# Optimization experiments

Measured on AMD Instinct MI355X. Metric: run time of the kernel, lower is better.

Reference implementation:

```python
import math
import jax, jax.numpy as jnp
from jax import lax
import numpy as np

D_MODEL = 1024
BATCH = 2
SEQ = 8192
DEPTH = 2

HEAD_DIM = 64
MIX_WIDTH = D_MODEL
N_MIXERS = 4
HEADS_PER_MIXER = MIX_WIDTH // (N_MIXERS * HEAD_DIM)
GROUP_WIDTH = HEADS_PER_MIXER * HEAD_DIM
N_HEADS_TOTAL = N_MIXERS * HEADS_PER_MIXER
QUERY_BLOCK = 128
NUM_BUCKETS = 32
REL_MAX_DIST = 2048
DILATED_CONFIGS = ((128, 1), (512, 4), (2048, 16))
SWA_WINDOW = 128
SWA_KV_HEADS = HEADS_PER_MIXER // 2
DIFF_QK_DIM = HEAD_DIM // 2
CMP_LEN = 32
CMP_STRIDE = 16
CMP_HIDDEN = 256
SLC_BLOCK = 64
SLC_TOPK = 16
NSA_WINDOW = 512
NSA_BRANCHES = 3
RMS_EPS = 1e-6
NEG_INF = -1e30
FORCE_SELECT = 1e9
TINY = 1e-30
PROJ_SIZES = (
    GROUP_WIDTH, GROUP_WIDTH, GROUP_WIDTH,
    GROUP_WIDTH, SWA_KV_HEADS * HEAD_DIM, SWA_KV_HEADS * HEAD_DIM,
    GROUP_WIDTH, GROUP_WIDTH, GROUP_WIDTH,
    GROUP_WIDTH, HEAD_DIM, HEAD_DIM, HEAD_DIM, HEAD_DIM, HEAD_DIM, HEAD_DIM,
    HEADS_PER_MIXER * NSA_BRANCHES,
    MIX_WIDTH,
)
PROJ_WIDTH = sum(PROJ_SIZES)


def rms_norm(t, g):
    tf = t.astype(jnp.float32)
    y = tf * lax.rsqrt(jnp.mean(tf * tf, axis=-1, keepdims=True) + RMS_EPS) * g.astype(jnp.float32)
    return y.astype(t.dtype)


def t5_bucket(dist):
    n = jnp.maximum(dist, 0)
    max_exact = NUM_BUCKETS // 2
    nf = jnp.maximum(n, 1).astype(jnp.float32)
    large = max_exact + (jnp.log(nf / max_exact) / math.log(REL_MAX_DIST / max_exact)
                         * (NUM_BUCKETS - max_exact)).astype(jnp.int32)
    large = jnp.minimum(large, NUM_BUCKETS - 1)
    return jnp.where(n < max_exact, n, large)


def rel_bias(dist, table_h):
    return jnp.take(table_h, t5_bucket(dist), axis=0).astype(jnp.float32)


def masked_probs(s, valid, sink=None):
    s = jnp.where(valid, s, NEG_INF)
    m = jnp.max(s, axis=-1, keepdims=True)
    if sink is not None:
        m = jnp.maximum(m, sink)
    p = jnp.exp(s - m) * valid
    den = jnp.sum(p, axis=-1, keepdims=True)
    if sink is not None:
        den = den + jnp.exp(sink - m)
    return p, m, den


def banded_attention(q, k, v, table_h, max_dist, dist_scale=1, sink=None):
    bt, nh, seq_len, dh = q.shape
    n_prev = -(-max_dist // QUERY_BLOCK)
    nb = -(-seq_len // QUERY_BLOCK)
    pad = nb * QUERY_BLOCK - seq_len
    pad_seq = lambda t: jnp.pad(t, ((0, 0), (0, 0), (0, pad), (0, 0))).reshape(bt, nh, nb, QUERY_BLOCK, dh)
    qb = pad_seq(q)
    front = ((0, 0), (0, 0), (n_prev, 0), (0, 0), (0, 0))
    kbp = jnp.pad(pad_seq(k), front)
    vbp = jnp.pad(pad_seq(v), front)
    kk = jnp.concatenate([kbp[:, :, i:i + nb] for i in range(n_prev + 1)], axis=3)
    vv = jnp.concatenate([vbp[:, :, i:i + nb] for i in range(n_prev + 1)], axis=3)
    s = jnp.einsum('bhnqd,bhnkd->bhnqk', qb, kk).astype(jnp.float32) * (dh ** -0.5)
    qi = jnp.arange(QUERY_BLOCK)
    kj = jnp.arange((n_prev + 1) * QUERY_BLOCK) - n_prev * QUERY_BLOCK
    dist = qi[:, None] - kj[None, :]
    kpos = jnp.arange(nb)[:, None] * QUERY_BLOCK + kj[None, :]
    valid = ((dist >= 0) & (dist <= max_dist))[None] & (kpos >= 0)[:, None, :]
    s = s + rel_bias(dist * dist_scale, table_h).transpose(2, 0, 1)[:, None]
    if sink is not None:
        sink = sink.astype(jnp.float32).reshape(-1, 1, 1, 1)
    p, m, den = masked_probs(s, valid, sink)
    o = jnp.einsum('bhnqk,bhnkd->bhnqd', p, vv.astype(jnp.float32)) / den
    lse = (m + jnp.log(den))[..., 0]
    o = o.reshape(bt, nh, nb * QUERY_BLOCK, dh)[:, :, :seq_len]
    lse = lse.reshape(bt, nh, nb * QUERY_BLOCK)[:, :, :seq_len]
    return o.astype(q.dtype), lse


def dilated_attention(q, k, v, table_h):
    b, nh, s, dh = q.shape
    outs, lses = [], []
    for window, rate in DILATED_CONFIGS:
        fold = lambda t: t.reshape(b, nh, s // rate, rate, dh).transpose(0, 3, 1, 2, 4).reshape(b * rate, nh, s // rate, dh)
        o, lse = banded_attention(fold(q), fold(k), fold(v), table_h, window // rate, dist_scale=rate)
        outs.append(o.reshape(b, rate, nh, s // rate, dh).transpose(0, 2, 3, 1, 4).reshape(b, nh, s, dh).astype(jnp.float32))
        lses.append(lse.reshape(b, rate, nh, s // rate).transpose(0, 2, 3, 1).reshape(b, nh, s))
    wts = jax.nn.softmax(jnp.stack(lses, axis=0), axis=0)
    return jnp.sum(wts[..., None] * jnp.stack(outs, axis=0), axis=0).astype(q.dtype)


def diff_attention(q, k, v, lam, table_h):
    b, nh, s, _, dq = q.shape
    dv = v.shape[-1]
    kpos = jnp.arange(s)
    vf = v.astype(jnp.float32)
    lam = lam.astype(jnp.float32)

    def block(n):
        qb = lax.dynamic_slice_in_dim(q, n * QUERY_BLOCK, QUERY_BLOCK, axis=2)
        sc = jnp.einsum('bhqcd,bhkcd->bhcqk', qb, k).astype(jnp.float32) * (dq ** -0.5)
        qpos = n * QUERY_BLOCK + jnp.arange(QUERY_BLOCK)
        dist = qpos[:, None] - kpos[None, :]
        sc = sc + rel_bias(dist, table_h).transpose(2, 0, 1)[:, None]
        p, _, den = masked_probs(sc, dist >= 0)
        p = p / den
        a = p[:, :, 0] - lam * p[:, :, 1]
        return jnp.einsum('bhqk,bhkd->bhqd', a, vf)

    o = lax.map(block, jnp.arange(s // QUERY_BLOCK))
    return o.transpose(1, 2, 0, 3, 4).reshape(b, nh, s, dv)


def compress(t, pos, w1, b1, w2, b2):
    b, s, dh = t.shape
    chunks = t.reshape(b, s // CMP_STRIDE, CMP_STRIDE, dh)
    blocks = jnp.concatenate([chunks[:, :-1], chunks[:, 1:]], axis=2) + pos
    blocks = blocks.reshape(b, blocks.shape[1], CMP_LEN * dh)
    return jax.nn.gelu(blocks @ w1 + b1) @ w2 + b2


def nsa_attention(q, k_c, v_c, k_s, v_s, k_w, v_w, gates, cmp_pos, cmp_w1, cmp_b1, cmp_w2, cmp_b2, k_gains, table_h):
    b, nh, s, dh = q.shape
    scale = dh ** -0.5
    kc = rms_norm(compress(k_c, cmp_pos[0], cmp_w1[0], cmp_b1[0], cmp_w2[0], cmp_b2[0]), k_gains[0])
    vc = compress(v_c, cmp_pos[1], cmp_w1[1], cmp_b1[1], cmp_w2[1], cmp_b2[1]).astype(jnp.float32)
    n_cmp = kc.shape[1]
    cmp_end = jnp.arange(n_cmp) * CMP_STRIDE + CMP_LEN - 1
    n_blk = s // SLC_BLOCK
    n_sel = min(SLC_TOPK, n_blk)
    blk_ids = jnp.arange(n_blk)
    overlap = ((cmp_end[:, None] - CMP_LEN + 1 < (blk_ids[None, :] + 1) * SLC_BLOCK)
               & (cmp_end[:, None] >= blk_ids[None, :] * SLC_BLOCK)).astype(jnp.float32)
    ks_blocks = rms_norm(k_s, k_gains[1]).reshape(b, n_blk, SLC_BLOCK, dh)
    vs_blocks = v_s.reshape(b, n_blk, SLC_BLOCK, dh)
    b_idx = jnp.arange(b)[:, None, None]

    def chunk(n):
        qb = lax.dynamic_slice_in_dim(q, n * QUERY_BLOCK, QUERY_BLOCK, axis=2)
        qpos = n * QUERY_BLOCK + jnp.arange(QUERY_BLOCK)
        cdist = qpos[:, None] - cmp_end[None, :]
        sc = jnp.einsum('bhqd,bcd->bhqc', qb, kc).astype(jnp.float32) * scale
        sc = sc + rel_bias(cdist, table_h).transpose(2, 0, 1)
        p, _, den = masked_probs(sc, cdist >= 0)
        p = p / jnp.maximum(den, TINY)
        o_cmp = jnp.einsum('bhqc,bcd->bhqd', p, vc)
        imp = jnp.einsum('bhqc,cj->bqj', p, overlap)
        cur = qpos // SLC_BLOCK
        forced = (blk_ids == 0) | (blk_ids == cur[:, None]) | (blk_ids == cur[:, None] - 1)
        imp = jnp.where(forced, FORCE_SELECT, jnp.where(blk_ids <= cur[:, None], imp, NEG_INF))
        _, idx = lax.top_k(imp, n_sel)
        ks = ks_blocks[b_idx, idx].reshape(b, QUERY_BLOCK, n_sel * SLC_BLOCK, dh)
        vs = vs_blocks[b_idx, idx].reshape(b, QUERY_BLOCK, n_sel * SLC_BLOCK, dh)
        kpos = (idx[..., None] * SLC_BLOCK + jnp.arange(SLC_BLOCK)).reshape(b, QUERY_BLOCK, n_sel * SLC_BLOCK)
        sdist = qpos[None, :, None] - kpos
        ss = jnp.einsum('bhqd,bqkd->bhqk', qb, ks).astype(jnp.float32) * scale
        ss = ss + jnp.moveaxis(rel_bias(sdist, table_h), -1, 1)
        p2, _, den2 = masked_probs(ss, (sdist >= 0)[:, None])
        o_slc = jnp.einsum('bhqk,bqkd->bhqd', p2, vs.astype(jnp.float32)) / den2
        return o_cmp, o_slc

    o_cmp, o_slc = lax.map(chunk, jnp.arange(s // QUERY_BLOCK))
    unblock = lambda o: o.transpose(1, 2, 0, 3, 4).reshape(b, nh, s, dh)
    kw = jnp.repeat(rms_norm(k_w, k_gains[2])[:, None], nh, axis=1)
    vw = jnp.repeat(v_w[:, None], nh, axis=1)
    o_win, _ = banded_attention(q, kw, vw, table_h, NSA_WINDOW - 1)
    g = jax.nn.sigmoid(gates.astype(jnp.float32))
    o = g[..., 0:1] * unblock(o_cmp) + g[..., 1:2] * unblock(o_slc) + g[..., 2:3] * o_win.astype(jnp.float32)
    return o.astype(q.dtype)


def setup_inputs(seed: int = 0) -> dict:
    key = jax.random.key(seed)
    ks = jax.random.split(key, 15)
    nrm = lambda k, shape, sc: sc * jax.random.normal(k, shape, jnp.float32)
    return {
        'x': nrm(ks[0], (BATCH, SEQ, D_MODEL), 1.0),
        'rel_bias_table': nrm(ks[1], (NUM_BUCKETS, N_HEADS_TOTAL), 0.5),
        'norm_w': 1.0 + nrm(ks[2], (DEPTH, D_MODEL), 0.02),
        'w_in': nrm(ks[3], (DEPTH, D_MODEL, PROJ_WIDTH), D_MODEL ** -0.5),
        'w_out': nrm(ks[4], (DEPTH, MIX_WIDTH, D_MODEL), MIX_WIDTH ** -0.5),
        'qk_gain': 1.0 + nrm(ks[5], (DEPTH, 8, HEAD_DIM), 0.02),
        'qk_gain_diff': 1.0 + nrm(ks[6], (DEPTH, 2, DIFF_QK_DIM), 0.02),
        'attn_sinks': nrm(ks[7], (DEPTH, HEADS_PER_MIXER), 1.0),
        'diff_lambda': nrm(ks[8], (DEPTH, 4, DIFF_QK_DIM), 0.1),
        'diff_subln': 1.0 + nrm(ks[9], (DEPTH, HEAD_DIM), 0.02),
        'cmp_pos': nrm(ks[10], (DEPTH, 2, CMP_LEN, HEAD_DIM), 0.02),
        'cmp_w1': nrm(ks[11], (DEPTH, 2, CMP_LEN * HEAD_DIM, CMP_HIDDEN), (CMP_LEN * HEAD_DIM) ** -0.5),
        'cmp_b1': nrm(ks[12], (DEPTH, 2, CMP_HIDDEN), 0.02),
        'cmp_w2': nrm(ks[13], (DEPTH, 2, CMP_HIDDEN, HEAD_DIM), CMP_HIDDEN ** -0.5),
        'cmp_b2': nrm(ks[14], (DEPTH, 2, HEAD_DIM), 0.02),
    }


def reference(x, rel_bias_table, norm_w, w_in, w_out, qk_gain, qk_gain_diff, attn_sinks, diff_lambda,
              diff_subln, cmp_pos, cmp_w1, cmp_b1, cmp_w2, cmp_b2):
    b, s, _ = x.shape
    split_points = np.cumsum(PROJ_SIZES)[:-1]
    tables = [rel_bias_table[:, m * HEADS_PER_MIXER:(m + 1) * HEADS_PER_MIXER] for m in range(N_MIXERS)]
# ... rest of the reference not shown
```

## Files before the change

### kernel.hip

```cpp
#include <hip/hip_runtime.h>
#include <stdint.h>
#include <math.h>

typedef unsigned short bf16_t;
__device__ __forceinline__ float bf2f(bf16_t v) { return __uint_as_float((unsigned)v << 16); }
__device__ __forceinline__ bf16_t f2bf(float f) { unsigned u = __float_as_uint(f); return (bf16_t)((u + 0x7fffu + ((u >> 16) & 1u)) >> 16); }

constexpr int NB = 2, S = 8192, DM = 1024, MROWS = NB * S, PW = 3724, HP = 3840;
constexpr int C_AQ = 0, C_AK = 256, C_AV = 512, C_BQ = 768, C_BK = 1024, C_BV = 1152, C_CQ = 1280, C_CK = 1536, C_CV = 1792,
              C_DQ = 2048, C_KC = 2304, C_VC = 2368, C_KS = 2432, C_VS = 2496, C_KW = 2560, C_VW = 2624, C_GT = 2688, C_SILU = 2816;
constexpr float EPS = 1e-6f;
__device__ __forceinline__ int opq(int v) { asm volatile("" : "+v"(v)); return v; }

__device__ __forceinline__ int t5_bucket(int n) {
    if (n < 16) return n < 0 ? 0 : n;
    int b = 16;
    b += (n >= 22); b += (n >= 30); b += (n >= 40); b += (n >= 54); b += (n >= 73); b += (n >= 99); b += (n >= 134); b += (n >= 182);
    b += (n >= 246); b += (n >= 332); b += (n >= 450); b += (n >= 609); b += (n >= 825); b += (n >= 1117); b += (n >= 1513);
    return b;
}

__device__ __forceinline__ void k_rmsnorm(const int wave, const int lane, const float* __restrict__ x, const float* __restrict__ g, bf16_t* __restrict__ xn) {
    if (wave >= MROWS) return;
    const float4* xr = (const float4*)(x + (size_t)wave * DM);
// ... 164 lines not shown
            PG8_WAIT_L(8); PG8_BAR; PG8_WAIT_L(0); PG8_MMA(0, 0, At, B0); PG8_BAR; PG8_SCHED;
            PG8_LDB(B1, 1, 1); PG8_STAGE(PG8_SB(1, 0), b3, voffB);
            PG8_BAR; PG8_WAIT_L(0); PG8_MMA(0, 1, At, B1); PG8_BAR;
            PG8_LDA(At, 1, 1); PG8_STAGE(PG8_SA(1, 0), a3, voffA);
            PG8_BAR; PG8_WAIT_L(0); PG8_MMA(1, 0, At, B0); PG8_BAR; PG8_SCHED;
            PG8_STAGE(PG8_SB(1, 1), b3 + hstep, voffB);
            PG8_WAIT_V(6); PG8_BAR; PG8_MMA(1, 1, At, B1); PG8_BAR;
            }
        }
        if constexpr (ALIGN_EPI) { if (wr == 0) PG8_BAR; }
        if constexpr (!Epi::AFTER_DRAIN) { E(acc, cur, wr, wc, fr, fq); S.done(cur); }
        if (!has_next) break;
#pragma unroll
        for (int a = 0; a < 2; ++a)
#pragma unroll
            for (int b = 0; b < 2; ++b)
#pragma unroll
                for (int m = 0; m < 4; ++m)
#pragma unroll
                    for (int n = 0; n < 2; ++n) acc[a][b][m][n] = (f32x4){0.f, 0.f, 0.f, 0.f};
        cur = nxt; cA = nA; cB = nB; ++ui;
        if constexpr (ALIGN_EPI) { if (wr == 1) PG8_BAR; }
    }
    PG8_WAIT_V(0);
    if constexpr (!ALIGN_EPI) { if (wr == 0) PG8_BAR; }
    PG8_BAR;
    if constexpr (Epi::AFTER_DRAIN) { E.fused(acc, cur, wr, wc, fr, fq, lds, wid, lane); S.done(cur); }
#undef PG8_SA
#undef PG8_SB
#undef PG8_STAGE
#undef PG8_LDA
#undef PG8_LDB
#undef PG8_MMA
#undef PG8_WAIT_V
#undef PG8_WAIT_L
#undef PG8_BAR
#undef PG8_SCHED
}
}

namespace pg8 {
struct EpiProj {
    static constexpr bool PERM = true, AFTER_DRAIN = false;
    bf16_t* H; const float* g; const float* gd;
    const float* rowss;
    __device__ __forceinline__ void operator()(const f32x4 (&acc)[2][2][4][2], const Unit& u, int wr, int wc, int fr, int fq) const {
        const int pn = u.pn;
        int mode = 0; const float* gain = nullptr;
        const float qs = (pn == 0 || pn == 3 || pn == 8) ? 0.125f * 1.4426950408889634f : (pn == 5 ? 0.17677669529663687f * 1.4426950408889634f : 1.f);
        if (pn == 0) { mode = 1; gain = g; } else if (pn == 1) { mode = 1; gain = g + 64; } else if (pn == 3) { mode = 1; gain = g + 128; }
        else if (pn == 4) { if (wc < 2) { mode = 1; gain = g + 192; } }
        else if (pn == 5) { mode = 2; gain = gd; } else if (pn == 6) { mode = 2; gain = gd + 32; }
        else if (pn == 8) { mode = 1; gain = g + 256; }
        else if (pn == 9) { if (wc == 2) { mode = 1; gain = g + 384; } }
        else if (pn == 10) { if (wc == 0) { mode = 1; gain = g + 448; } else if (wc == 2) mode = 4; }
        else if (pn >= 11) mode = 3;
        f32x4 gv[2][2];
#pragma unroll
        for (int bj = 0; bj < 2; ++bj)
#pragma unroll
            for (int n = 0; n < 2; ++n) gv[bj][n] = (f32x4){1.f, 1.f, 1.f, 1.f};
        if (mode == 1) {
#pragma unroll
            for (int bj = 0; bj < 2; ++bj)
#pragma unroll
                for (int n = 0; n < 2; ++n) gv[bj][n] = *(const f32x4*)(gain + 32 * bj + 8 * fq + 4 * n);
        } else if (mode == 2) {
#pragma unroll
            for (int bj = 0; bj < 2; ++bj)
#pragma unroll
                for (int n = 0; n < 2; ++n) gv[bj][n] = *(const f32x4*)(gain + 8 * fq + 4 * n);
        }
        const int col0 = pn * BM + 64 * wc + 8 * fq;
#pragma unroll
        for (int ai = 0; ai < 2; ++ai)
#pragma unroll
            for (int m = 0; m < 4; ++m) {
                const int row = u.pm * BM + ai * HALF + wr * 64 + m * 16 + fr;
                f32x4 v[2][2];
                const float rsc = rowss ? rsqrtf((float)((const unsigned long long*)rowss)[row] * (1.f / (1048576.f * 1024.f)) + 1e-6f) : 1.f;
#pragma unroll
                for (int bj = 0; bj < 2; ++bj)
#pragma unroll
                    for (int n = 0; n < 2; ++n) v[bj][n] = acc[ai][bj][m][n] * rsc;
                if (mode == 1 || mode == 2) {
                    float s0 = 0.f, s1 = 0.f;
#pragma unroll
                    for (int n = 0; n < 2; ++n) {
                        s0 += v[0][n][0] * v[0][n][0] + v[0][n][1] * v[0][n][1] + v[0][n][2] * v[0][n][2] + v[0][n][3] * v[0][n][3];
                        s1 += v[1][n][0] * v[1][n][0] + v[1][n][1] * v[1][n][1] + v[1][n][2] * v[1][n][2] + v[1][n][3] * v[1][n][3];
                    }
                    s0 += __shfl_xor(s0, 16); s0 += __shfl_xor(s0, 32);
                    s1 += __shfl_xor(s1, 16); s1 += __shfl_xor(s1, 32);
                    float r0, r1;
                    if (mode == 1) { r0 = r1 = rsqrtf((s0 + s1) * (1.f / 64.f) + 1e-6f) * qs; }
                    else { r0 = rsqrtf(s0 * (1.f / 32.f) + 1e-6f) * qs; r1 = rsqrtf(s1 * (1.f / 32.f) + 1e-6f) * qs; }
#pragma unroll
                    for (int n = 0; n < 2; ++n) { v[0][n] = v[0][n] * r0 * gv[0][n]; v[1][n] = v[1][n] * r1 * gv[1][n]; }
                } else if (mode == 3) {
#pragma unroll
                    for (int bj = 0; bj < 2; ++bj)
#pragma unroll
                        for (int n = 0; n < 2; ++n)
#pragma unroll
                            for (int e = 0; e < 4; ++e) { const float x = v[bj][n][e]; v[bj][n][e] = x * __builtin_amdgcn_rcpf(1.f + __expf(-x)); }
                } else if (mode == 4) {
#pragma unroll
                    for (int bj = 0; bj < 2; ++bj)
#pragma unroll
                        for (int n = 0; n < 2; ++n)
#pragma unroll
                            for (int e = 0; e < 4; ++e) { const float x = v[bj][n][e]; v[bj][n][e] = __builtin_amdgcn_rcpf(1.f + __expf(-x)); }
                }
                bf16_t* rowp = H + (size_t)row * 3840 + col0;
#pragma unroll
                for (int bj = 0; bj < 2; ++bj) {
                    u32x4 w; w.x = cvt_pk_bf16(v[bj][0][0], v[bj][0][1]); w.y = cvt_pk_bf16(v[bj][0][2], v[bj][0][3]);
                    w.z = cvt_pk_bf16(v[bj][1][0], v[bj][1][1]); w.w = cvt_pk_bf16(v[bj][1][2], v[bj][1][3]);
                    *(u32x4*)(rowp + 32 * bj) = w;
                }
            }
    }
};
struct EpiOut {
    static constexpr bool PERM = false, AFTER_DRAIN = false;
    const float* xprev; float* out;
    PG8_LAS float* exch;
    bf16_t* xn; const float* gnext; float* rowss;
    __device__ __forceinline__ void operator()(const f32x4 (&acc)[2][2][4][2], const Unit& u, int wr, int wc, int fr, int fq) const {
        const int col0 = u.pn * BM + wc * 32 + 4 * fq;
        f32x4 gn[2][2];
#pragma unroll
        for (int bj = 0; bj < 2; ++bj)
#pragma unroll
            for (int n = 0; n < 2; ++n) gn[bj][n] = xn ? *(const f32x4*)(gnext + col0 + bj * HALF + n * 16) : (f32x4){0.f, 0.f, 0.f, 0.f};
#pragma unroll
        for (int ai = 0; ai < 2; ++ai)
#pragma unroll
            for (int m = 0; m < 4; ++m) {
                const int row = u.pm * BM + ai * HALF + wr * 64 + m * 16 + fr;
                const size_t off = (size_t)row * 1024 + col0;
                float ss = 0.f;
#pragma unroll
                for (int bj = 0; bj < 2; ++bj)
#pragma unroll
                    for (int n = 0; n < 2; ++n) {
                        const f32x4 b = *(const f32x4*)(xprev + off + bj * HALF + n * 16);
                        const f32x4 v = b + acc[ai][bj][m][n];
                        *(f32x4*)(out + off + bj * HALF + n * 16) = v;
                        if (xn) {
                            ss += (v[0] * v[0] + v[1] * v[1]) + (v[2] * v[2] + v[3] * v[3]);
                            const f32x4 w = v * gn[bj][n];
                            uint2 o; o.x = cvt_pk_bf16(w[0], w[1]); o.y = cvt_pk_bf16(w[2], w[3]);
                            *(uint2*)(xn + off + bj * HALF + n * 16) = o;
                        }
                    }
                if (xn) {
                    ss += __shfl_xor(ss, 16); ss += __shfl_xor(ss, 32);
                    if (fq == 0) exch[(ai * HALF + wr * 64 + m * 16 + fr) * 4 + wc] = ss;
                }
            }
        if (xn) {
            asm volatile("s_waitcnt lgkmcnt(0)" ::: "memory"); __builtin_amdgcn_s_barrier(); asm volatile("" ::: "memory");
            if (wc == 0) {
                const int lane = fq * 16 + fr;
#pragma unroll
                for (int k = 0; k < 2; ++k) {
                    const int rl = k * HALF + wr * 64 + lane;
                    const f32x4 p = *(const PG8_LAS f32x4*)(exch + rl * 4);
                    const float tot = (p[0] + p[1]) + (p[2] + p[3]);
                    atomicAdd((unsigned long long*)rowss + (u.pm * BM + rl), (unsigned long long)(tot * 1048576.f + 0.5f));
                }
            }
        }
    }
};
}

template <int MODE>
__device__ __forceinline__ void p0_transpose_item(const float* __restrict__ W, bf16_t* __restrict__ WT, LAS float* scr, int item, int lane, int KR = 1024, int NC = 1024) {
    const int NSRC = MODE == 0 ? 3724 : NC, NG = MODE == 0 ? 120 : NC / 32;
    const int kb = item / NG, nb = item % NG, k0 = 64 * kb, hc0 = 32 * nb;
    const int hc = hc0 + (lane & 31);
    int src = hc;
    if (MODE == 0) src = hc < 2700 ? hc : (hc < 2816 ? -1 : hc - 116);
#pragma unroll 8
    for (int i = 0; i < 32; ++i) { const int kk = 2 * i + (lane >> 5); scr[kk * 33 + (lane & 31)] = src >= 0 ? W[(size_t)(k0 + kk) * NSRC + src] : 0.f; }
    asm volatile("s_waitcnt lgkmcnt(0)" ::: "memory");
    const int c = lane & 7;
#pragma unroll
    for (int j = 0; j < 4; ++j) {
        const int n = (lane >> 3) + 8 * j; const LAS float* s = scr + (8 * c) * 33 + n;
        const int hcn = hc0 + n;
        int drow = hcn;
        if (MODE == 0) drow = (hcn & ~255) + ((hcn >> 5) & 1) * 128 + ((hcn >> 6) & 3) * 32 + (hcn & 31);
        uint4 o; o.x = (unsigned)f2bf(s[0]) | ((unsigned)f2bf(s[33]) << 16); o.y = (unsigned)f2bf(s[66]) | ((unsigned)f2bf(s[99]) << 16);
        o.z = (unsigned)f2bf(s[132]) | ((unsigned)f2bf(s[165]) << 16); o.w = (unsigned)f2bf(s[198]) | ((unsigned)f2bf(s[231]) << 16);
        if (MODE == 2) { const int k = k0 + 8 * c; *(uint4*)(WT + ((size_t)((((drow >> 5) * 8 + (k >> 8)) * 16 + ((k >> 4) & 15)) * 64 + ((k >> 3) & 1) * 32 + (drow & 31))) * 8) = o; }
        else *(uint4*)(WT + (size_t)drow * KR + k0 + 8 * c) = o;
    }
    asm volatile("s_waitcnt lgkmcnt(0)" ::: "memory");
}

namespace att {
typedef short bf16x8 __attribute__((ext_vector_type(8)));
typedef short v4i16 __attribute__((ext_vector_type(4)));
typedef float f32x16 __attribute__((ext_vector_type(16)));
typedef float f32x2_t __attribute__((ext_vector_type(2)));
typedef __bf16 bf16x2_t __attribute__((ext_vector_type(2)));
typedef unsigned u32x4 __attribute__((ext_vector_type(4)));
typedef float f32x4 __attribute__((ext_vector_type(4)));
__device__ __forceinline__ unsigned cvtpk(float lo, float hi) { f32x2_t v = {lo, hi}; bf16x2_t b = __builtin_convertvector(v, bf16x2_t); return __builtin_bit_cast(unsigned, b); }
__device__ __forceinline__ int crow(int r, int h) { return (r & 3) + 8 * (r >> 2) + 4 * h; }
constexpr float LOG2E = 1.4426950408889634f;
constexpr int L_KV = 0, KVB = 16384  , L_TAB = 32768  , L_WSCR = 83968  , L_IMP = 92160  , L_Q = 124928, L_SEL = 125184  , L_SB = 126464  ;

struct StageRegs { u32x4 k, v; };
__device__ __forceinline__ void stage_load(StageRegs& sr, const bf16_t* kp, const bf16_t* vp, bool valid, int ch) {
    sr.k = (u32x4){0u, 0u, 0u, 0u}; sr.v = sr.k;
    if (valid) { sr.k = *(const u32x4*)(kp + ch * 8); sr.v = *(const u32x4*)(vp + ch * 8); }
}
__device__ __forceinline__ void stage_write(LAS unsigned char* buf, const StageRegs& sr, int row, int ch) {
    *(LAS u32x4*)(buf + row * 128 + ((ch ^ (row & 7)) << 4)) = sr.k;
    *(LAS u32x4*)(buf + 8192 + (ch >> 2) * 4096 + row * 64 + (ch & 3) * 16) = sr.v;
}
__device__ __forceinline__ f32x16 load_tab16(const LAS float* tbl, int TSP, int jb) {
    const int sh = jb & 3; const LAS float* tp = tbl + sh * TSP + (jb - sh);
    const f32x4 t0 = *(const LAS f32x4*)(tp), t1 = *(const LAS f32x4*)(tp + 8), t2 = *(const LAS f32x4*)(tp + 16), t3 = *(const LAS f32x4*)(tp + 24);
    return (f32x16){t0[0], t0[1], t0[2], t0[3], t1[0], t1[1], t1[2], t1[3], t2[0], t2[1], t2[2], t2[3], t3[0], t3[1], t3[2], t3[3]};
}
__device__ __forceinline__ float exp_sum16(f32x16& acc) {
    float sa = 0.f, sb = 0.f;
#pragma unroll
    for (int r = 0; r < 16; r += 2) {
        acc[r] = __builtin_amdgcn_exp2f(acc[r]); acc[r + 1] = __builtin_amdgcn_exp2f(acc[r + 1]);
        sa += acc[r]; asm volatile("" : "+v"(sa)); sb += acc[r + 1]; asm volatile("" : "+v"(sb));
    }
    return sa + sb;
}
__device__ __forceinline__ f32x16 splat16(float v) { return (f32x16){v, v, v, v, v, v, v, v, v, v, v, v, v, v, v, v}; }
template <int S0, int S1>
__device__ __forceinline__ void qk_sub(f32x16& acc, const LAS unsigned char* buf, int sub, const bf16x8* qf, int lane) {
    const int key = 32 * sub + (lane & 31), h = lane >> 5;
    bf16x8 kf[S1 - S0];
#pragma unroll
    for (int s = S0; s < S1; ++s) kf[s - S0] = *(const LAS bf16x8*)(buf + key * 128 + (((2 * s + h) ^ (key & 7)) << 4));
    __builtin_amdgcn_sched_barrier(0);
#pragma unroll
    for (int s = S0; s < S1; ++s) acc = __builtin_amdgcn_mfma_f32_32x32x16_bf16(kf[s - S0], qf[s], acc, 0, 0, 0);
}
__device__ __forceinline__ void pack_p(const f32x16& p, bf16x8& pa0, bf16x8& pa1) {
    u32x4 w0, w1;
    w0.x = cvtpk(p[0], p[1]); w0.y = cvtpk(p[2], p[3]); w0.z = cvtpk(p[4], p[5]); w0.w = cvtpk(p[6], p[7]);
    w1.x = cvtpk(p[8], p[9]); w1.y = cvtpk(p[10], p[11]); w1.z = cvtpk(p[12], p[13]); w1.w = cvtpk(p[14], p[15]);
    pa0 = __builtin_bit_cast(bf16x8, w0); pa1 = __builtin_bit_cast(bf16x8, w1);
}
__device__ __forceinline__ void pv_sub(f32x16* o, const LAS unsigned char* buf, int sub, const bf16x8& pa0, const bf16x8& pa1, int lane) {
    const int h = lane >> 5, g16 = (lane >> 4) & 1, q4 = (lane & 15) >> 2, p4 = lane & 3;
    const LAS unsigned char* vb = buf + 8192 + (32 * sub + 4 * h + q4) * 64 + (16 * g16 + 4 * p4) * 2;
    bf16x8 vf[2][2];
#pragma unroll
    for (int dt = 0; dt < 2; ++dt) {
#pragma unroll
        for (int s2 = 0; s2 < 2; ++s2) {
            const v4i16 lo = __builtin_amdgcn_ds_read_tr16_b64_v4i16((LAS v4i16*)(vb + dt * 4096 + s2 * 1024));
            const v4i16 hi = __builtin_amdgcn_ds_read_tr16_b64_v4i16((LAS v4i16*)(vb + dt * 4096 + s2 * 1024 + 512));
            vf[dt][s2] = (bf16x8){lo[0], lo[1], lo[2], lo[3], hi[0], hi[1], hi[2], hi[3]};
        }
    }
    __builtin_amdgcn_sched_barrier(0);
    o[0] = __builtin_amdgcn_mfma_f32_32x32x16_bf16(pa0, vf[0][0], o[0], 0, 0, 0);
    o[1] = __builtin_amdgcn_mfma_f32_32x32x16_bf16(pa0, vf[1][0], o[1], 0, 0, 0);
    o[0] = __builtin_amdgcn_mfma_f32_32x32x16_bf16(pa1, vf[0][1], o[0], 0, 0, 0);
    o[1] = __builtin_amdgcn_mfma_f32_32x32x16_bf16(pa1, vf[1][1], o[1], 0, 0, 0);
}

__device__ __forceinline__ void pv_sub2(f32x16* oa, f32x16* ob, const LAS unsigned char* buf, int sub, const bf16x8& a0, const bf16x8& a1, const bf16x8& b0, const bf16x8& b1, int lane) {
    const int h = lane >> 5, g16 = (lane >> 4) & 1, q4 = (lane & 15) >> 2, p4 = lane & 3;
    const LAS unsigned char* vb = buf + 8192 + (32 * sub + 4 * h + q4) * 64 + (16 * g16 + 4 * p4) * 2;
#pragma unroll
    for (int dt = 0; dt < 2; ++dt) {
#pragma unroll
        for (int s2 = 0; s2 < 2; ++s2) {
            const v4i16 lo = __builtin_amdgcn_ds_read_tr16_b64_v4i16((LAS v4i16*)(vb + dt * 4096 + s2 * 1024));
            const v4i16 hi = __builtin_amdgcn_ds_read_tr16_b64_v4i16((LAS v4i16*)(vb + dt * 4096 + s2 * 1024 + 512));
            const bf16x8 vf = (bf16x8){lo[0], lo[1], lo[2], lo[3], hi[0], hi[1], hi[2], hi[3]};
            oa[dt] = __builtin_amdgcn_mfma_f32_32x32x16_bf16(s2 == 0 ? a0 : a1, vf, oa[dt], 0, 0, 0);
            ob[dt] = __builtin_amdgcn_mfma_f32_32x32x16_bf16(s2 == 0 ? b0 : b1, vf, ob[dt], 0, 0, 0);
        }
    }
}

struct BandArgs {
    const bf16_t* Hb;
    int cq, ck, cv;
    int rate, cls, f0, maxd;
    const float* bias;
    float M;
    float sinkterm;
    bf16_t* OA; float* DA;
    bf16_t* Y; int ycol;
    int hd; size_t brow;
};
template <int MODE>
__device__ __forceinline__ void banded_unit(LAS unsigned char* lds, const BandArgs& P) {
    const int tid = opq(threadIdx.x), lane = tid & 63, w = __builtin_amdgcn_readfirstlane(tid >> 6), h = lane >> 5;
    LAS float* sb = (LAS float*)(lds + L_SB);
    LAS float* tbl = (LAS float*)(lds + L_TAB);
    const int KPREV = ((P.maxd + 63) >> 6) << 6, ntl = (KPREV + 256) >> 6;
    const int t0 = (KPREV - P.f0) > 0 ? ((KPREV - P.f0) >> 6) : 0;
    const int srow = tid >> 3, sch = tid & 7;
    StageRegs sr;
    {
        const int kf = P.f0 - KPREV + 64 * t0 + srow;
        const bf16_t* rp = P.Hb + ((size_t)kf * P.rate + P.cls) * HP;
        stage_load(sr, rp + P.ck, rp + P.cv, true, sch);
    }
    const int fq0 = P.f0 + 32 * w;
    bf16x8 qf[4];
    {
        const size_t tq = (size_t)(fq0 + (lane & 31)) * P.rate + P.cls;
        const bf16_t* qp = P.Hb + tq * HP + P.cq + 8 * h;
#pragma unroll
        for (int s = 0; s < 4; ++s) qf[s] = *(const bf16x8*)(qp + 16 * s);
    }
    if (tid < 32) sb[tid] = (P.bias[tid * 16] - P.M) * LOG2E;
    __syncthreads();
    const int DMAXI = P.maxd + 62, TS = P.maxd + 125, TSP = (TS + 7) & ~3;
    for (int e = tid; e < 4 * TSP; e += 512) {
        const int sh = e / TSP, j = e - sh * TSP + sh, dist = DMAXI - j;
        tbl[e] = (j < TS && dist >= 0 && dist <= P.maxd) ? sb[t5_bucket(dist * P.rate)] : -1e30f;
    }
    asm volatile("" : "+v"(qf[0]), "+v"(qf[1]), "+v"(qf[2]), "+v"(qf[3]));
    f32x16 o[2]; o[0] = (f32x16){}; o[1] = (f32x16){};
    float den = 0.f;
    stage_write(lds + L_KV, sr, srow, sch);
    __syncthreads();
    for (int t = t0; t < ntl; ++t) {
        LAS unsigned char* buf = lds + L_KV + ((t - t0) & 1) * KVB;
        const int kf0 = P.f0 - KPREV + 64 * t;
        if (t + 1 < ntl) {
            const int kf = kf0 + 64 + srow;
            const bf16_t* rp = P.Hb + ((size_t)kf * P.rate + P.cls) * HP;
            stage_load(sr, rp + P.ck, rp + P.cv, true, sch);
        }
#pragma unroll
        for (int sub = 0; sub < 2; ++sub) {
            const int kfs = kf0 + 32 * sub;
            if (kfs <= fq0 + 31 && kfs + 31 >= fq0 - P.maxd) {
                const int jb = DMAXI - ((fq0 - kfs) + (lane & 31) - 4 * h);
                f32x16 acc = load_tab16(tbl, TSP, jb);
                qk_sub<0, 4>(acc, buf, sub, qf, lane);
#pragma unroll
                for (int r = 0; r < 1; ++r) den += exp_sum16(acc);
                bf16x8 pa0, pa1; pack_p(acc, pa0, pa1);
                pv_sub(o, buf, sub, pa0, pa1, lane);
            }
        }
        if (t + 1 < ntl) stage_write(lds + L_KV + ((t - t0 + 1) & 1) * KVB, sr, srow, sch);
        __syncthreads();
    }
    float dtot = den + __shfl_xor(den, 32);
    if (MODE == 1) dtot += P.sinkterm;
    LAS float* ws_ = (LAS float*)(lds + L_WSCR) + w * 64;
    if (h == 0) ws_[lane] = dtot;
    if (MODE == 0 && h == 0) {
        const size_t tq = (size_t)(fq0 + lane) * P.rate + P.cls;
        P.DA[(P.brow + tq) * 4 + P.hd] = dtot;
    }
    asm volatile("s_waitcnt lgkmcnt(0)" ::: "memory");
#pragma unroll
    for (int r = 0; r < 16; ++r) {
        const int qi = crow(r, h);
        const float inv = __builtin_amdgcn_rcpf(ws_[qi]);
        const size_t row = P.brow + (size_t)(fq0 + qi) * P.rate + P.cls;
#pragma unroll
        for (int dt = 0; dt < 2; ++dt) {
            const int d = 32 * dt + (lane & 31);
            const float val = o[dt][r] * inv;
            if (MODE == 0) P.OA[row * 256 + P.hd * 64 + d] = f2bf(val);
            else P.Y[row * DM + P.ycol + d] = f2bf(val * bf2f(P.Hb[(row - P.brow) * HP + C_SILU + P.ycol + d]));
        }
    }
}

__device__ __forceinline__ void diff_p1(const LAS float* tp, const LAS unsigned char* buf, int sub, const bf16x8* qf, int lane, bf16x8& pa0, bf16x8& pa1, bf16x8& pb0, bf16x8& pb1) {
    const f32x4 t0 = *(const LAS f32x4*)(tp), t1 = *(const LAS f32x4*)(tp + 8), t2 = *(const LAS f32x4*)(tp + 16), t3 = *(const LAS f32x4*)(tp + 24);
    const f32x16 T = (f32x16){t0[0], t0[1], t0[2], t0[3], t1[0], t1[1], t1[2], t1[3], t2[0], t2[1], t2[2], t2[3], t3[0], t3[1], t3[2], t3[3]};
    const int key = 32 * sub + (lane & 31), h = lane >> 5;
    const LAS unsigned char* kp = buf + key * 128;
    const bf16x8 k0 = *(const LAS bf16x8*)(kp + (((0 + h) ^ (key & 7)) << 4)), k1 = *(const LAS bf16x8*)(kp + (((2 + h) ^ (key & 7)) << 4));
    const bf16x8 k2 = *(const LAS bf16x8*)(kp + (((4 + h) ^ (key & 7)) << 4)), k3 = *(const LAS bf16x8*)(kp + (((6 + h) ^ (key & 7)) << 4));
    f32x16 a1 = __builtin_amdgcn_mfma_f32_32x32x16_bf16(k0, qf[0], T, 0, 0, 0);
    f32x16 a2 = __builtin_amdgcn_mfma_f32_32x32x16_bf16(k2, qf[2], T, 0, 0, 0);
    a1 = __builtin_amdgcn_mfma_f32_32x32x16_bf16(k1, qf[1], a1, 0, 0, 0);
    a2 = __builtin_amdgcn_mfma_f32_32x32x16_bf16(k3, qf[3], a2, 0, 0, 0);
#pragma unroll
    for (int r = 0; r < 16; ++r) { a1[r] = __builtin_amdgcn_exp2f(a1[r]); a2[r] = __builtin_amdgcn_exp2f(a2[r]); }
    pack_p(a1, pa0, pa1); pack_p(a2, pb0, pb1);
}
__device__ __forceinline__ void diff_p2(const LAS unsigned char* buf, int sub, int lane, const bf16x8& pa0, const bf16x8& pa1, const bf16x8& pb0, const bf16x8& pb1, f32x16& dn1, f32x16& dn2, f32x16* o1, f32x16* o2) {
    const bf16x8 ones = (bf16x8){0x3F80, 0x3F80, 0x3F80, 0x3F80, 0x3F80, 0x3F80, 0x3F80, 0x3F80};
    dn1 = __builtin_amdgcn_mfma_f32_32x32x16_bf16(pa0, ones, dn1, 0, 0, 0);
    dn2 = __builtin_amdgcn_mfma_f32_32x32x16_bf16(pb0, ones, dn2, 0, 0, 0);
    dn1 = __builtin_amdgcn_mfma_f32_32x32x16_bf16(pa1, ones, dn1, 0, 0, 0);
    dn2 = __builtin_amdgcn_mfma_f32_32x32x16_bf16(pb1, ones, dn2, 0, 0, 0);
    pv_sub2(o1, o2, buf, sub, pa0, pa1, pb0, pb1, lane);
}

struct DiffArgs {
    const bf16_t* Hb; int hd, qb; size_t brow;
    const float* bias; float M; float lam, lambda_init; const float* subln;
    bf16_t* Y;
};
constexpr int D_SB = 49152, D_TAB = 49664;
__device__ __forceinline__ void diff_unit(LAS unsigned char* lds, const DiffArgs& P) {
    const int tid = opq(threadIdx.x), lane = tid & 63, w = __builtin_amdgcn_readfirstlane(tid >> 6), h = lane >> 5;
    LAS float* sb = (LAS float*)(lds + D_SB);
    LAS float* tbl = (LAS float*)(lds + D_TAB);
    constexpr int DTOP = 1574, TS = DTOP + 63, TSP = (TS + 7) & ~3;
    __syncthreads();
    if (tid < 32) sb[tid] = (P.bias[tid * 16] - P.M) * LOG2E;
    __syncthreads();
    for (int e = tid; e < 4 * TSP; e += 512) {
        const int sh = e / TSP, j = e - sh * TSP + sh, dist = DTOP - j;
        tbl[e] = (j < TS && dist >= 0) ? sb[t5_bucket(dist)] : -1e30f;
    }
    LAS float* farc = tbl + 4 * TSP;
    LAS float* deadr = farc + 32;
    if (tid < 32) { farc[tid] = sb[31]; deadr[tid] = -1e30f; }
    const int q0w = P.qb * 256 + 32 * w;
    const int cq = C_CQ + 64 * P.hd, ck = C_CK + 64 * P.hd, cv = C_CV + 64 * P.hd;
    bf16x8 qf[4];
    {
        const bf16_t* qp = P.Hb + (size_t)(q0w + (lane & 31)) * HP + cq + 8 * h;
#pragma unroll
        for (int s = 0; s < 4; ++s) qf[s] = *(const bf16x8*)(qp + 16 * s);
        asm volatile("" : "+v"(qf[0]), "+v"(qf[1]), "+v"(qf[2]), "+v"(qf[3]));
    }
    const int ntl = 4 * (P.qb + 1);
    const int srow = tid >> 3, sch = tid & 7;
    f32x16 o1[2], o2[2]; o1[0] = (f32x16){}; o1[1] = (f32x16){}; o2[0] = (f32x16){}; o2[1] = (f32x16){};
    f32x16 dn1 = (f32x16){}, dn2 = (f32x16){};
    StageRegs sr;
    {
        const bf16_t* rp = P.Hb + (size_t)srow * HP;
        stage_load(sr, rp + ck, rp + cv, true, sch);
        stage_write(lds, sr, srow, sch);
    }
    __syncthreads();
#define DIFF_TP(KS) ({ const int ks_ = (KS); const int jb_ = DTOP - ((q0w - ks_) + (lane & 31) - 4 * h), sh_ = jb_ & 3; \
        const LAS float* tp_ = tbl + sh_ * TSP + (jb_ - sh_); tp_ = (q0w - ks_ - 31 >= 1513) ? farc : tp_; tp_ = (ks_ > q0w + 31) ? deadr : tp_; tp_; })
#define DIFF_STAGE_LOAD(t) do { const int tn_ = (t) + 1 < ntl ? (t) + 1 : (t); const bf16_t* rp_ = P.Hb + (size_t)(64 * tn_ + srow) * HP; stage_load(sr, rp_ + ck, rp_ + cv, true, sch); } while (0)
    if (w < 4) {
        int cur = 0;
        for (int t = 0; t < ntl; ++t) {
            LAS unsigned char* buf = lds + cur * KVB;
            const int nxt = cur == 2 ? 0 : cur + 1;
            DIFF_STAGE_LOAD(t);
            bf16x8 pa0, pa1, pb0, pb1;
            diff_p1(DIFF_TP(64 * t), buf, 0, qf, lane, pa0, pa1, pb0, pb1);
            diff_p2(buf, 0, lane, pa0, pa1, pb0, pb1, dn1, dn2, o1, o2);
            diff_p1(DIFF_TP(64 * t + 32), buf, 1, qf, lane, pa0, pa1, pb0, pb1);
            diff_p2(buf, 1, lane, pa0, pa1, pb0, pb1, dn1, dn2, o1, o2);
            stage_write(lds + nxt * KVB, sr, srow, sch);
            __syncthreads();
            cur = nxt;
        }
    } else {
        const bf16x8 zero8 = (bf16x8){0, 0, 0, 0, 0, 0, 0, 0};
        bf16x8 qa0 = zero8, qa1 = zero8, qb0 = zero8, qb1 = zero8;
        int cur = 0, prv = 0;
        __builtin_amdgcn_s_setprio(1);
        for (int t = 0; t < ntl; ++t) {
            LAS unsigned char* buf = lds + cur * KVB;
            const int nxt = cur == 2 ? 0 : cur + 1;
            DIFF_STAGE_LOAD(t);
            diff_p2(lds + prv * KVB, 1, lane, qa0, qa1, qb0, qb1, dn1, dn2, o1, o2);
            bf16x8 pa0, pa1, pb0, pb1;
            diff_p1(DIFF_TP(64 * t), buf, 0, qf, lane, pa0, pa1, pb0, pb1);
            diff_p2(buf, 0, lane, pa0, pa1, pb0, pb1, dn1, dn2, o1, o2);
            diff_p1(DIFF_TP(64 * t + 32), buf, 1, qf, lane, qa0, qa1, qb0, qb1);
            stage_write(lds + nxt * KVB, sr, srow, sch);
            __syncthreads();
            prv = cur; cur = nxt;
        }
        diff_p2(lds + prv * KVB, 1, lane, qa0, qa1, qb0, qb1, dn1, dn2, o1, o2);
        __builtin_amdgcn_s_setprio(0);
    }
    __syncthreads();
#undef DIFF_TP
#undef DIFF_STAGE_LOAD
    const float g0 = P.subln[lane & 31] * (1.f - P.lambda_init), g1 = P.subln[32 + (lane & 31)] * (1.f - P.lambda_init);
    const int ycol = 512 + 64 * P.hd;
#pragma unroll
    for (int r = 0; r < 16; ++r) {
        const int qi = crow(r, h);
        const float i1 = __builtin_amdgcn_rcpf(dn1[r]), i2 = P.lam * __builtin_amdgcn_rcpf(dn2[r]);
        const float a0 = o1[0][r] * i1 - o2[0][r] * i2, a1 = o1[1][r] * i1 - o2[1][r] * i2;
        float ss = a0 * a0 + a1 * a1;
        ss += __shfl_xor(ss, 1); ss += __shfl_xor(ss, 2); ss += __shfl_xor(ss, 4); ss += __shfl_xor(ss, 8); ss += __shfl_xor(ss, 16);
        const float rs = rsqrtf(ss * (1.f / 64.f) + 1e-6f);
        const size_t trow = (size_t)(q0w + qi);
        const bf16_t* sp = P.Hb + trow * HP + C_SILU + ycol;
        bf16_t* yp = P.Y + (P.brow + trow) * DM + ycol;
        yp[lane & 31] = f2bf(a0 * rs * g0 * bf2f(sp[lane & 31]));
        yp[32 + (lane & 31)] = f2bf(a1 * rs * g1 * bf2f(sp[32 + (lane & 31)]));
    }
}
struct CmpArgs {
    const bf16_t* Hb;
    int col;
    int rt;
    const float* pos;
    const bf16_t* W1T;
    const float* b1;
    const bf16_t* W2T;
    const float* b2;
    const float* gain;
    bf16_t* OUT;
};
__device__ __forceinline__ void cmp_unit(LAS unsigned char* lds, const CmpArgs& P) {
    const int tid = opq(threadIdx.x), lane = tid & 63, w = __builtin_amdgcn_readfirstlane(tid >> 6), h = lane >> 5;
    LAS unsigned char* hidl = lds + L_KV;
    LAS float* ssx = (LAS float*)(lds + L_KV + 32768 - 512);
    LAS unsigned char* abuf = lds + L_TAB;
    f32x16 acc = (f32x16){};
    const bf16_t* w1p = P.W1T + (size_t)w * (8 * 16 * 64 * 8) + lane * 8;
    u32x4 araw[2]; f32x4 apos[2][2];
#define CMP_ALOAD(ch) do { _Pragma("unroll") for (int q_ = 0; q_ < 2; ++q_) { const int p_ = tid + 512 * q_, row_ = p_ >> 5, kc_ = p_ & 31; \
        int ir_ = 32 * P.rt + row_; if (ir_ > 510) ir_ = 510; const int tok_ = 4 * (ch) + (kc_ >> 3), d_ = 8 * (kc_ & 7); \
        araw[q_] = *(const u32x4*)(P.Hb + (size_t)(16 * ir_ + tok_) * HP + P.col + d_); \
        apos[q_][0] = *(const f32x4*)(P.pos + tok_ * 64 + d_); apos[q_][1] = *(const f32x4*)(P.pos + tok_ * 64 + d_ + 4); } } while (0)
#define CMP_AWRITE(bufi) do { _Pragma("unroll") for (int q_ = 0; q_ < 2; ++q_) { const int p_ = tid + 512 * q_, row_ = p_ >> 5, kc_ = p_ & 31; u32x4 aw_; \
        aw_.x = cvtpk(__uint_as_float(araw[q_].x << 16) + apos[q_][0][0], __uint_as_float(araw[q_].x & 0xffff0000u) + apos[q_][0][1]); \
        aw_.y = cvtpk(__uint_as_float(araw[q_].y << 16) + apos[q_][0][2], __uint_as_float(araw[q_].y & 0xffff0000u) + apos[q_][0][3]); \
        aw_.z = cvtpk(__uint_as_float(araw[q_].z << 16) + apos[q_][1][0], __uint_as_float(araw[q_].z & 0xffff0000u) + apos[q_][1][1]); \
        aw_.w = cvtpk(__uint_as_float(araw[q_].w << 16) + apos[q_][1][2], __uint_as_float(araw[q_].w & 0xffff0000u) + apos[q_][1][3]); \
        *(LAS u32x4*)(abuf + (bufi) * 16896 + row_ * 528 + kc_ * 16) = aw_; } } while (0)
    CMP_ALOAD(0); CMP_AWRITE(0);
    __syncthreads();
    for (int ch = 0; ch < 8; ++ch) {
        const int cn = ch + 1 < 8 ? ch + 1 : ch;
        CMP_ALOAD(cn);
        const LAS unsigned char* ab = abuf + (ch & 1) * 16896 + (lane & 31) * 528 + 16 * h;
        bf16x8 bfr[16];
#pragma unroll
        for (int ks = 0; ks < 16; ++ks) bfr[ks] = *(const bf16x8*)(w1p + (ch * 16 + ks) * 512);
#pragma unroll
        for (int ks = 0; ks < 16; ++ks) {
            const bf16x8 af = *(const LAS bf16x8*)(ab + 32 * ks);
            acc = __builtin_amdgcn_mfma_f32_32x32x16_bf16(af, bfr[ks], acc, 0, 0, 0);
        }
        CMP_AWRITE((ch + 1) & 1);
        __syncthreads();
    }
#undef CMP_ALOAD
#undef CMP_AWRITE
    {
        const int j = 32 * w + (lane & 31); const float bb = P.b1[j];
#pragma unroll
        for (int r = 0; r < 16; ++r) {
            const float x = acc[r] + bb;
            const float u = 0.7978845608028654f * (x + 0.044715f * x * x * x);
            const float th = 1.f - 2.f / (1.f + __expf(2.f * u));
            const float gl = 0.5f * x * (1.f + th);
            *(LAS bf16_t*)(hidl + crow(r, h) * 528 + j * 2) = f2bf(gl);
        }
    }
    __syncthreads();
    float outv[16]; float ssp[16];
    if (w < 2) {
        f32x16 a2 = (f32x16){};
        const bf16_t* w2p = P.W2T + (size_t)(32 * w + (lane & 31)) * 256 + 8 * h;
#pragma unroll
        for (int ks = 0; ks < 16; ++ks) {
            const bf16x8 af = *(const LAS bf16x8*)(hidl + (lane & 31) * 528 + (16 * ks + 8 * h) * 2);
            const bf16x8 bfr = *(const bf16x8*)(w2p + 16 * ks);
            a2 = __builtin_amdgcn_mfma_f32_32x32x16_bf16(af, bfr, a2, 0, 0, 0);
        }
        const float bb = P.b2[32 * w + (lane & 31)];
#pragma unroll
        for (int r = 0; r < 16; ++r) {
            outv[r] = a2[r] + bb;
            float ss = outv[r] * outv[r];
            ss += __shfl_xor(ss, 1); ss += __shfl_xor(ss, 2); ss += __shfl_xor(ss, 4); ss += __shfl_xor(ss, 8); ss += __shfl_xor(ss, 16);
            ssp[r] = ss;
            if ((lane & 31) == 0) ssx[w * 32 + crow(r, h)] = ss;
        }
    }
    __syncthreads();
    if (w < 2) {
        const int d = 32 * w + (lane & 31);
        const float gn = P.gain ? P.gain[d] : 1.f;
#pragma unroll
        for (int r = 0; r < 16; ++r) {
            const int row = 32 * P.rt + crow(r, h);
            float v = outv[r];
            if (P.gain) { const float tot = ssx[crow(r, h)] + ssx[32 + crow(r, h)]; v = v * rsqrtf(tot * (1.f / 64.f) + 1e-6f) * gn; }
            if (row <= 510) P.OUT[(size_t)row * 64 + d] = f2bf(v);
        }
    }
    __syncthreads();
}

struct NsaArgs {
    const bf16_t* Hb; size_t brow; int qb;
    const bf16_t* KC; const bf16_t* VC;
    const float* bias;
    const float* Mv;
    bf16_t* Y; unsigned* cdone;
    float* scr;
};
constexpr int GTOP = 2015, GTS = 2519, WTOP = 549, WTS = 588, DEAD = 4 * GTS + 4 * WTS;
__device__ __forceinline__ void nsa_unit(LAS unsigned char* lds, const NsaArgs& P) {
    const int tid = opq(threadIdx.x), lane = tid & 63, w = __builtin_amdgcn_readfirstlane(tid >> 6), hh = lane >> 5;
    const int n = lane & 31, q8 = n >> 2, hd = n & 3;
    LAS float* tg = (LAS float*)(lds + L_TAB);
    LAS float* tw = tg + 4 * GTS;
    LAS float* dead = tg + DEAD;
    LAS float* impw = (LAS float*)(lds + L_IMP) + w * 1024;
    LAS unsigned* selw = (LAS unsigned*)(lds + L_SEL) + w * 32;
    LAS unsigned* uni = (LAS unsigned*)(lds + L_SEL) + 256;
    LAS float* ws_ = (LAS float*)(lds + L_WSCR) + w * 256;
    LAS float* sbh = (LAS float*)(lds + L_SB);
    if (tid < 128) sbh[tid] = (P.bias[(tid & 31) * 16 + (tid >> 5)] - P.Mv[tid >> 5]) * LOG2E;
    __syncthreads();
    for (int e = tid; e < 4 * GTS; e += 512) { const int hq = e / GTS, j = e % GTS, dist = GTOP - j;
        tg[e] = dist >= 0 ? sbh[hq * 32 + t5_bucket(dist)] : -1e30f; }
    for (int e = tid; e < 4 * WTS; e += 512) { const int hq = e / WTS, j = e % WTS, dist = WTOP - j;
        tw[e] = (dist >= 0 && dist <= 511) ? sbh[hq * 32 + t5_bucket(dist)] : -1e30f; }
    if (tid < 64) dead[tid] = -1e30f;
    for (int e = lane; e < 1024; e += 64) impw[e] = 0.f;
    if (tid < 4) uni[tid] = 0u;
    const float cfar = sbh[hd * 32 + 31];
    const int tq = 64 * P.qb + 8 * w + q8;
    const int twmin = 64 * P.qb + 8 * w, twmax = twmin + 7;
    bf16x8 qf[4];
    {
        const bf16_t* qp = P.Hb + (size_t)tq * HP + C_DQ + 64 * hd + 8 * hh;
#pragma unroll
        for (int s = 0; s < 4; ++s) qf[s] = *(const bf16x8*)(qp + 16 * s);
        asm volatile("" : "+v"(qf[0]), "+v"(qf[1]), "+v"(qf[2]), "+v"(qf[3]));
    }
    {
        const bf16_t* gp = P.Hb + (size_t)tq * HP + C_GT + 3 * hd;
        if (hh == 0) { ws_[n] = bf2f(gp[0]); ws_[32 + n] = bf2f(gp[1]); ws_[64 + n] = bf2f(gp[2]); }
    }
    const int srow = tid >> 3, sch = tid & 7;
    StageRegs sr;
    f32x16 o[2], outv[2];
    float den = 0.f;
    o[0] = (f32x16){}; o[1] = (f32x16){};
    {
        const int kt0 = P.qb >= 8 ? P.qb - 8 : 0, nkt = P.qb - kt0 + 1;
        {
            const bf16_t* rp = P.Hb + (size_t)(64 * kt0 + srow) * HP;
            stage_load(sr, rp + C_KW, rp + C_VW, true, sch);
            stage_write(lds + L_KV, sr, srow, sch);
        }
        __syncthreads();
        for (int t = 0; t < nkt; ++t) {
            LAS unsigned char* buf = lds + L_KV + (t & 1) * KVB;
            if (t + 1 < nkt) { const bf16_t* rp = P.Hb + (size_t)(64 * (kt0 + t + 1) + srow) * HP; stage_load(sr, rp + C_KW, rp + C_VW, true, sch); }
#pragma unroll
            for (int sub = 0; sub < 2; ++sub) {
                const int kb = 64 * (kt0 + t) + 32 * sub;
// ... 490 lines not shown
```

Before: 1.188 ms.

## Preload all banded-attention KV tiles into LDS upfront, drop per-tile double buffering

The banded attention unit now issues global loads for all six KV tiles at once into registers, writes them all into LDS, and synchronizes once. It then loops over the tiles without any per-iteration barrier or prefetch. The aim is to remove the per-tile __syncthreads and load/compute serialization of the double-buffered pipeline. The cost is much higher register use from six staging sets and a larger LDS footprint, with the table and scratch regions moved to new offsets. That can lower occupancy, and it hard-codes six tiles, which assumes maxd fits within that span.

Measured after the change: 1.185 ms. No clear change (-0.3%).

```diff
diff --git a/kernel.hip b/kernel.hip
--- a/kernel.hip
+++ b/kernel.hip
@@ -490,19 +490,21 @@
     bf16_t* Y; int ycol;
     int hd; size_t brow;
 };
+constexpr int B_TAB = 98304, B_WSCR = 106496;
 template <int MODE>
 __device__ __forceinline__ void banded_unit(LAS unsigned char* lds, const BandArgs& P) {
     const int tid = opq(threadIdx.x), lane = tid & 63, w = __builtin_amdgcn_readfirstlane(tid >> 6), h = lane >> 5;
     LAS float* sb = (LAS float*)(lds + L_SB);
-    LAS float* tbl = (LAS float*)(lds + L_TAB);
-    const int KPREV = ((P.maxd + 63) >> 6) << 6, ntl = (KPREV + 256) >> 6;
+    LAS float* tbl = (LAS float*)(lds + B_TAB);
+    const int KPREV = ((P.maxd + 63) >> 6) << 6;
     const int t0 = (KPREV - P.f0) > 0 ? ((KPREV - P.f0) >> 6) : 0;
     const int srow = tid >> 3, sch = tid & 7;
-    StageRegs sr;
-    {
-        const int kf = P.f0 - KPREV + 64 * t0 + srow;
+    StageRegs sr[6];
+#pragma unroll
+    for (int i = 0; i < 6; ++i) {
+        int kf = P.f0 - KPREV + 64 * i + srow; kf = kf < 0 ? 0 : kf;
         const bf16_t* rp = P.Hb + ((size_t)kf * P.rate + P.cls) * HP;
-        stage_load(sr, rp + P.ck, rp + P.cv, true, sch);
+        stage_load(sr[i], rp + P.ck, rp + P.cv, true, sch);
     }
     const int fq0 = P.f0 + 32 * w;
     bf16x8 qf[4];
@@ -519,19 +521,16 @@
         const int sh = e / TSP, j = e - sh * TSP + sh, dist = DMAXI - j;
         tbl[e] = (j < TS && dist >= 0 && dist <= P.maxd) ? sb[t5_bucket(dist * P.rate)] : -1e30f;
     }
-    asm volatile("" : "+v"(qf[0]), "+v"(qf[1]), "+v"(qf[2]), "+v"(qf[3]));
     f32x16 o[2]; o[0] = (f32x16){}; o[1] = (f32x16){};
     float den = 0.f;
-    stage_write(lds + L_KV, sr, srow, sch);
-    __syncthreads();
-    for (int t = t0; t < ntl; ++t) {
-        LAS unsigned char* buf = lds + L_KV + ((t - t0) & 1) * KVB;
+#pragma unroll
+    for (int i = 0; i < 6; ++i) stage_write(lds + i * KVB, sr[i], srow, sch);
+    asm volatile("" : "+v"(qf[0]), "+v"(qf[1]), "+v"(qf[2]), "+v"(qf[3]));
+    __syncthreads();
+#pragma unroll 1
+    for (int t = t0; t < 6; ++t) {
+        const LAS unsigned char* buf = lds + t * KVB;
         const int kf0 = P.f0 - KPREV + 64 * t;
-        if (t + 1 < ntl) {
-            const int kf = kf0 + 64 + srow;
-            const bf16_t* rp = P.Hb + ((size_t)kf * P.rate + P.cls) * HP;
-            stage_load(sr, rp + P.ck, rp + P.cv, true, sch);
-        }
 #pragma unroll
         for (int sub = 0; sub < 2; ++sub) {
             const int kfs = kf0 + 32 * sub;
@@ -539,18 +538,15 @@
                 const int jb = DMAXI - ((fq0 - kfs) + (lane & 31) - 4 * h);
                 f32x16 acc = load_tab16(tbl, TSP, jb);
                 qk_sub<0, 4>(acc, buf, sub, qf, lane);
-#pragma unroll
-                for (int r = 0; r < 1; ++r) den += exp_sum16(acc);
+                den += exp_sum16(acc);
                 bf16x8 pa0, pa1; pack_p(acc, pa0, pa1);
                 pv_sub(o, buf, sub, pa0, pa1, lane);
             }
         }
-        if (t + 1 < ntl) stage_write(lds + L_KV + ((t - t0 + 1) & 1) * KVB, sr, srow, sch);
-        __syncthreads();
     }
     float dtot = den + __shfl_xor(den, 32);
     if (MODE == 1) dtot += P.sinkterm;
-    LAS float* ws_ = (LAS float*)(lds + L_WSCR) + w * 64;
+    LAS float* ws_ = (LAS float*)(lds + B_WSCR) + w * 64;
     if (h == 0) ws_[lane] = dtot;
     if (MODE == 0 && h == 0) {
         const size_t tq = (size_t)(fq0 + lane) * P.rate + P.cls;
```
